# Kernel tuning notes

Hardware: AMD Instinct MI355X
Metric: run time of the kernel (lower is better)

## Reference

```python
import jax, jax.numpy as jnp
from jax import lax

D_MODEL = 1024
BATCH = 16
SEQ = 256
DEPTH = 4
DEC_BATCH = 4
DEC_SEQ = 4096
PAST_LEN = 512

GRID_W = 64
D_MIX = D_MODEL
N_DIR = 2
RW_HEADS = 4
RW_HEAD = 64
RW_W = RW_HEADS * RW_HEAD
RW_DECAY_RANK = 64
RW_A_RANK = 64
RW_GATE_RANK = 128
RW_GN_EPS = 64e-5
RW_IN = 3 * RW_W + N_DIR * RW_DECAY_RANK + N_DIR * RW_A_RANK + RW_GATE_RANK
MLA_HEADS = 8
MLA_NOPE = 64
MLA_ROPE = 32
MLA_V = 64
MLA_Q_RANK = 256
MLA_KV_RANK = 128
MLA_SCALE = (MLA_NOPE + MLA_ROPE) ** -0.5
ROPE_BASE = 10000.0
ROPE_AXIS_PAIRS = MLA_ROPE // 4
Q_BLOCK = 128
GM_GROUPS = 4
GM_GROUP_W = 64
GM_W = GM_GROUPS * GM_GROUP_W
CHUNK = 128
N_IN = RW_IN + MLA_Q_RANK + MLA_KV_RANK + MLA_ROPE + 2 * GM_W
D_FF = -(-8 * D_MODEL // (3 * 256)) * 256
ALPHA = (2 * DEPTH) ** 0.25
BETA = (8 * DEPTH) ** -0.25
F32 = jnp.float32


def _layer_norm(x, g, b, eps=1e-5):
    xf = x.astype(F32)
    mu = jnp.mean(xf, -1, keepdims=True)
    var = jnp.mean(jnp.square(xf - mu), -1, keepdims=True)
    return ((xf - mu) * lax.rsqrt(var + eps) * g + b).astype(x.dtype)


def _rms_norm(x, g, eps=1e-6):
    xf = x.astype(F32)
    return (xf * lax.rsqrt(jnp.mean(xf * xf, -1, keepdims=True) + eps) * g).astype(x.dtype)


def _axial_rope_tables(n_tok):
    rows = n_tok // GRID_W
    rr, cc = jnp.meshgrid(jnp.arange(rows), jnp.arange(GRID_W), indexing='ij')
    rr = rr.reshape(-1).astype(F32)
    cc = cc.reshape(-1).astype(F32)
    inv = ROPE_BASE ** (-jnp.arange(ROPE_AXIS_PAIRS, dtype=F32) / ROPE_AXIS_PAIRS)
    ang = jnp.concatenate([rr[:, None] * inv, cc[:, None] * inv], -1)
    return jnp.cos(ang), jnp.sin(ang)


def _apply_rope(x, cos, sin):
    half = x.shape[-1] // 2
    x1 = x[..., :half].astype(F32)
    x2 = x[..., half:].astype(F32)
    return jnp.concatenate([x1 * cos - x2 * sin, x1 * sin + x2 * cos], -1).astype(x.dtype)


def _centred_conv3(z, w):
    zp = jnp.pad(z, ((0, 0), (1, 1), (0, 0)))
    return zp[:, :-2] * w[0] + zp[:, 1:-1] * w[1] + zp[:, 2:] * w[2]


def _adaln(cond, w, b):
    return jnp.einsum('bd,de->be', jax.nn.silu(cond), w) + b


def _split_proj(h, w_in, rw_conv):
    z = jnp.einsum('btd,dn->btn', h, w_in)
    z_rw = _centred_conv3(z[..., :RW_IN], rw_conv)
    o = RW_IN
    zq = z[..., o:o + MLA_Q_RANK]
    o += MLA_Q_RANK
    zkv = z[..., o:o + MLA_KV_RANK]
    o += MLA_KV_RANK
    zkr = z[..., o:o + MLA_ROPE]
    o += MLA_ROPE
    zu = z[..., o:o + GM_W]
    zv = z[..., o + GM_W:o + 2 * GM_W]
    return z_rw, zq, zkv, zkr, zu, zv


def _rwkv7_bidir(z, s0, p):
    B, T, _ = z.shape
    H, N = RW_HEADS, RW_HEAD
    r = z[..., :RW_W]
    k = z[..., RW_W:2 * RW_W]
    v = z[..., 2 * RW_W:3 * RW_W]
    o = 3 * RW_W
    xw = z[..., o:o + N_DIR * RW_DECAY_RANK].reshape(B, T, N_DIR, RW_DECAY_RANK)
    o += N_DIR * RW_DECAY_RANK
    xa = z[..., o:o + N_DIR * RW_A_RANK].reshape(B, T, N_DIR, RW_A_RANK)
    o += N_DIR * RW_A_RANK
    xg = z[..., o:o + RW_GATE_RANK]
    w_log = -jax.nn.softplus(-(p['rw_w0'] + jnp.einsum('btdr,drc->btdc', jnp.tanh(xw), p['rw_w2']))) - 0.5
    decay = jnp.exp(-jnp.exp(w_log.astype(F32)))
    a = jax.nn.sigmoid(p['rw_a0'] + jnp.einsum('btdr,drc->btdc', xa, p['rw_a2']))
    g = jnp.einsum('btr,rc->btc', jax.nn.sigmoid(xg), p['rw_g2'])
    kk = (k * p['rw_kk']).reshape(B, T, H, N).astype(F32)
    kk = kk * lax.rsqrt(jnp.maximum(jnp.sum(kk * kk, -1, keepdims=True), 1e-24))
    k_d = k[:, :, None, :] * (1 + (a - 1) * p['rw_ka'])

    def per_dir(t):
        return jnp.moveaxis(t.reshape(B, T, N_DIR, H, N).astype(F32), 2, 0)

    def shared(t):
        return jnp.broadcast_to(t.reshape(B, T, H, N).astype(F32), (N_DIR, B, T, H, N))

    def time_major(t):
        return jnp.moveaxis(jnp.stack([t[0], t[1][:, ::-1]]), 2, 0)

    xs = tuple(time_major(t) for t in (shared(r), per_dir(decay), per_dir(k_d), shared(v), shared(kk), per_dir(a)))

    def step(S, inp):
        r_t, w_t, k_t, v_t, kk_t, a_t = inp
        s_kk = jnp.einsum('dbhvk,dbhk->dbhv', S, -kk_t)
        S = S * w_t[..., None, :] + s_kk[..., :, None] * (kk_t * a_t)[..., None, :] + v_t[..., :, None] * k_t[..., None, :]
        return S, jnp.einsum('dbhvk,dbhk->dbhv', S, r_t)

    s_fin, out = lax.scan(step, s0.astype(F32), xs)
    out = jnp.moveaxis(out, 0, 2)
    y = out[0] + out[1][:, ::-1]
    mu = jnp.mean(y, -1, keepdims=True)
    var = jnp.mean(jnp.square(y - mu), -1, keepdims=True)
    y = ((y - mu) * lax.rsqrt(var + RW_GN_EPS)).reshape(B, T, RW_W) * p['rw_gn_g'] + p['rw_gn_b']
    rk = jnp.sum(r.reshape(B, T, 1, H, N) * k_d.reshape(B, T, N_DIR, H, N) * p['rw_rk'], axis=(2, 4))[..., None]
    bonus = (rk * v.reshape(B, T, H, N)).reshape(B, T, RW_W).astype(F32)
    return ((y + bonus) * g).astype(z.dtype), s_fin


def _mla_qk(zq, zkv, zkr, p):
    B, T, _ = zq.shape
    q = jnp.einsum('btr,rn->btn', _rms_norm(zq, p['mla_q_norm']), p['mla_q_up'])
    q = q.reshape(B, T, MLA_HEADS, MLA_NOPE + MLA_ROPE)
    ckv = _rms_norm(zkv, p['mla_kv_norm'])
    return q[..., :MLA_NOPE], q[..., MLA_NOPE:], ckv, zkr


def _mla_expand(ckv, kv_up):
    B, T, _ = ckv.shape
    kv = jnp.einsum('btr,rn->btn', ckv, kv_up).reshape(B, T, MLA_HEADS, MLA_NOPE + MLA_V)
    return kv[..., :MLA_NOPE], kv[..., MLA_NOPE:]


def _mla_attend(q_nope, q_rope, k_nope, k_rope, v):
    B, Tq, H, _ = q_nope.shape
    nb = Tq // Q_BLOCK
    qn = jnp.swapaxes(q_nope.reshape(B, nb, Q_BLOCK, H, MLA_NOPE), 0, 1)
    qr = jnp.swapaxes(q_rope.reshape(B, nb, Q_BLOCK, H, MLA_ROPE), 0, 1)

    def block(args):
        qn_i, qr_i = args
        s = jnp.einsum('bqhd,bkhd->bhqk', qn_i, k_nope) + jnp.einsum('bqhr,bkr->bhqk', qr_i, k_rope)
        prob = jax.nn.softmax(s.astype(F32) * MLA_SCALE, axis=-1).astype(v.dtype)
        return jnp.einsum('bhqk,bkhd->bqhd', prob, v)

    o = lax.map(block, (qn, qr))
    return jnp.swapaxes(o, 0, 1).reshape(B, Tq, H * MLA_V)


def _chunk_mlp(zu, zv, p):
    B, T, _ = zu.shape
    u = jax.nn.gelu(zu)
    vf = jax.nn.gelu(zv).reshape(B, T, GM_GROUPS, GM_GROUP_W).astype(F32)
    mu = jnp.mean(vf, -1, keepdims=True)
    var = jnp.mean(jnp.square(vf - mu), -1, keepdims=True)
    vn = ((vf - mu) * lax.rsqrt(var + 1e-5)).reshape(B, T, GM_W) * p['gm_norm_g'] + p['gm_norm_b']
    vc = vn.astype(zu.dtype).reshape(B, T // CHUNK, CHUNK, GM_GROUPS, GM_GROUP_W)
    s = jnp.einsum('gpq,bnqgc->bnpgc', p['gm_ws'], vc) + p['gm_bs'].T[:, :, None]
    return u * s.reshape(B, T, GM_W)


def _swiglu(h, w_in, w_out):
    gu = jnp.einsum('btd,df->btf', h, w_in)
    return jnp.einsum('btf,fd->btd', jax.nn.silu(gu[..., :D_FF]) * gu[..., D_FF:], w_out)


def _trunk_layer(x, mod, p, s0, rope, ctx):
    shift1, scale1, gate1, shift2, scale2, gate2 = jnp.split(mod[:, None, :], 6, axis=-1)
    h = x * (1 + scale1) + shift1
    z_rw, zq, zkv, zkr, zu, zv = _split_proj(h, p['w_in'], p['rw_conv'])
    y_rw, s_fin = _rwkv7_bidir(z_rw, s0, p)
    q_nope, q_rope, ckv, krope = _mla_qk(zq, zkv, zkr, p)
    k_nope, v = _mla_expand(ckv, p['mla_kv_up'])
    k_rope = krope
    if rope is not None:
        cos, sin = rope
        q_rope = _apply_rope(q_rope, cos[:, None, :], sin[:, None, :])
        k_rope = _apply_rope(krope, cos, sin)
    if ctx is not None:
        ckv_c, krope_c = ctx
        k_nope_c, v_c = _mla_expand(ckv_c, p['mla_kv_up'])
        k_nope = jnp.concatenate([k_nope, k_nope_c], 1)
        k_rope = jnp.concatenate([k_rope, krope_c], 1)
        v = jnp.concatenate([v, v_c], 1)
    y_mla = _mla_attend(q_nope, q_rope, k_nope, k_rope, v)
    y_gm = _chunk_mlp(zu, zv, p)
    mix = jnp.einsum('btm,md->btd', jnp.concatenate([y_rw, y_mla, y_gm], -1), p['w_out'])
    x = _layer_norm(ALPHA * x + gate1 * mix, p['ln1_g'], p['ln1_b'])
    ff = _swiglu(x * (1 + scale2) + shift2, p['ffn_w_in'], p['ffn_w_out'])
    x = _layer_norm(ALPHA * x + gate2 * ff, p['ln2_g'], p['ln2_b'])
    return x, ckv, krope, s_fin


def setup_inputs(seed: int = 0) -> dict:
    key = jax.random.key(seed)
    ks = iter(jax.random.split(key, 48))
    L = DEPTH

    def nrm(shape, std):
        return std * jax.random.normal(next(ks), shape, F32)

    def gain(shape):
        return 1.0 + nrm(shape, 0.05)

    return {
        'x_prompt': nrm((BATCH, SEQ, D_MODEL), 1.0),
        'x_sample': nrm((DEC_BATCH, DEC_SEQ, D_MODEL), 1.0),
        'cache_ckv': nrm((DEC_BATCH, L, PAST_LEN, MLA_KV_RANK), 1.0),
        'cache_krope': nrm((DEC_BATCH, L, PAST_LEN, MLA_ROPE), 1.0),
        'state_rwkv': nrm((DEC_BATCH, L, N_DIR, RW_HEADS, RW_HEAD, RW_HEAD), 0.5),
        'c': nrm((DEC_BATCH, D_MODEL), 1.0),
        'c_ctx': nrm((D_MODEL,), 1.0),
        'ada_w': nrm((L, D_MODEL, 6 * D_MODEL), 0.5 * D_MODEL ** -0.5),
        'ada_b': nrm((L, 6 * D_MODEL), 0.02),
        'w_in': nrm((L, D_MODEL, N_IN), D_MODEL ** -0.5),
        'rw_conv': jnp.array([0.25, 0.5, 0.25], F32)[None, :, None] + nrm((L, 3, RW_IN), 0.05),
        'rw_w0': jax.random.uniform(next(ks), (L, N_DIR, RW_W), F32, -6.0, -1.0),
        'rw_w2': nrm((L, N_DIR, RW_DECAY_RANK, RW_W), 0.1 * RW_DECAY_RANK ** -0.5),
        'rw_a0': nrm((L, N_DIR, RW_W), 0.1),
        'rw_a2': nrm((L, N_DIR, RW_A_RANK, RW_W), 0.1 * RW_A_RANK ** -0.5),
        'rw_g2': nrm((L, RW_GATE_RANK, RW_W), RW_GATE_RANK ** -0.5),
        'rw_kk': 0.85 + nrm((L, RW_W), 0.05),
        'rw_ka': gain((L, RW_W)),
# ... rest of the reference not shown
```

## Files before the change

kernel.hip:

```cpp
#include <hip/hip_runtime.h>
#include <hip/hip_cooperative_groups.h>
#include <cstdint>
#include <cstdio>
namespace cg = cooperative_groups;

typedef unsigned short bf16_t;
typedef short bf16x8 __attribute__((ext_vector_type(8)));
typedef float f32x4 __attribute__((ext_vector_type(4)));
typedef float f32x2 __attribute__((ext_vector_type(2)));
typedef float f32x16 __attribute__((ext_vector_type(16)));
typedef unsigned u32x4 __attribute__((ext_vector_type(4)));
typedef unsigned u32x2 __attribute__((ext_vector_type(2)));

#define M_ALL 20480
#define M_CTX 4096
#define DM 1024
#define NIN 2080
#define DFF 2816
#define ALPHA_F 1.6817928305074290f
#define QSCALE (0.10206207261596575f * 1.4426950408889634f)
#define LAS __attribute__((address_space(3)))

#define ZQ 1152
#define ZKV 1408
#define ZKR 1536
#define ZU 1568
#define ZV 1824

#define LDS_STRIDE 72
#define TILE_BYTES (128 * LDS_STRIDE * 2)
#define RS_OFF (4 * TILE_BYTES)
#define SMEM_BYTES (RS_OFF + 1024)

struct P {
    const float *x_prompt, *x_sample, *cache_ckv, *cache_krope, *state_rwkv, *c, *c_ctx, *ada_w, *ada_b, *w_in, *rw_conv, *rw_w0, *rw_w2,
        *rw_a0, *rw_a2, *rw_g2, *rw_kk, *rw_ka, *rw_rk, *rw_gn_g, *rw_gn_b, *q_norm, *q_up, *kv_norm, *kv_up, *gm_g, *gm_b, *gm_ws, *gm_bs,
        *w_out, *ln1_g, *ln1_b, *ffn_in, *ffn_out, *ln2_g, *ln2_b;
    float* out;
    unsigned* bar; int* ctr; float* mod; float* ropeC; float* ropeS; bf16_t* CkvB;
    bf16_t *WtIn, *WtQ, *WtKVn, *WtKV, *WtOut, *WtF1, *WtF2, *WsB, *W2t, *A2t, *G2t;
    bf16_t *Z, *RKV, *Ee, *Aa, *Gg, *Qb, *Kb, *Kc, *Vt, *Vtc, *hbmix, *hidden;
    float* ydir;
};


struct Args { const float* in[36]; float* out; char* ws; };
typedef const __attribute__((address_space(4))) char* kargp_t;
constexpr size_t al256(size_t x) { return (x + 255) & ~(size_t)255; }
constexpr size_t OFF_BAR = 0;
constexpr size_t OFF_CTR = OFF_BAR + 16384;
constexpr size_t OFF_MOD = OFF_CTR + 4096;
constexpr size_t OFF_ROPEC = OFF_MOD + al256((size_t)4 * 5 * 6144 * 4);
constexpr size_t OFF_ROPES = OFF_ROPEC + 65536 * 4;
constexpr size_t OFF_CKVB = OFF_ROPES + 65536 * 4;
constexpr size_t OFF_WTIN = OFF_CKVB + (size_t)4 * 2048 * 128 * 2;
constexpr size_t OFF_WTQ = OFF_WTIN + (size_t)2176 * 1024 * 2;
constexpr size_t OFF_WTKVN = OFF_WTQ + (size_t)768 * 256 * 2;
constexpr size_t OFF_WTKV = OFF_WTKVN + (size_t)1024 * 128 * 2;
constexpr size_t OFF_WTOUT = OFF_WTKV + (size_t)1024 * 128 * 2;
constexpr size_t OFF_WTF1 = OFF_WTOUT + (size_t)1024 * 1024 * 2;
constexpr size_t OFF_WTF2 = OFF_WTF1 + (size_t)5632 * 1024 * 2;
constexpr size_t OFF_WSB = OFF_WTF2 + (size_t)1024 * DFF * 2;
constexpr size_t OFF_W2T = OFF_WSB + (size_t)65536 * 2;
constexpr size_t OFF_A2T = OFF_W2T + (size_t)2 * 256 * 64 * 2;
constexpr size_t OFF_G2T = OFF_A2T + (size_t)2 * 256 * 64 * 2;
constexpr size_t OFF_Z = OFF_G2T + (size_t)256 * 128 * 2;
constexpr size_t OFF_HIDDEN = OFF_Z;
constexpr size_t OFF_RKV = OFF_Z + al256((size_t)M_ALL * NIN * 2);
constexpr size_t OFF_EE = OFF_RKV + (size_t)M_ALL * 768 * 2;
constexpr size_t OFF_AA = OFF_EE + (size_t)2 * M_ALL * 256 * 2;
constexpr size_t OFF_GG = OFF_AA + (size_t)2 * M_ALL * 256 * 2;
constexpr size_t OFF_QB = OFF_GG + (size_t)M_ALL * 256 * 2;
constexpr size_t OFF_KB = OFF_QB + (size_t)M_ALL * 768 * 2;
constexpr size_t OFF_KC = OFF_KB + (size_t)M_ALL * 768 * 2;
constexpr size_t OFF_VT = OFF_KC + (size_t)2048 * 768 * 2;
constexpr size_t OFF_VTC = OFF_VT + (size_t)M_ALL * 512 * 2;
constexpr size_t OFF_YDIR = OFF_VTC + (size_t)2048 * 512 * 2;
constexpr size_t OFF_HBMIX = OFF_YDIR + (size_t)2 * M_ALL * 256 * 4;
constexpr size_t WS_TOTAL = OFF_HBMIX + (size_t)M_ALL * DM * 2;
static_assert(OFF_RKV + (size_t)M_ALL * 768 * 2 - OFF_HIDDEN >= (size_t)M_ALL * DFF * 2, "hidden overlay");

__device__ __forceinline__ P getP(kargp_t& kp) {
    asm volatile("" : "+s"(kp));
    typedef const float* const __attribute__((address_space(4)))* inp_t;
    inp_t in = (inp_t)kp;
    P p;
    p.x_prompt = in[0]; p.x_sample = in[1]; p.cache_ckv = in[2]; p.cache_krope = in[3]; p.state_rwkv = in[4]; p.c = in[5]; p.c_ctx = in[6];
    p.ada_w = in[7]; p.ada_b = in[8]; p.w_in = in[9]; p.rw_conv = in[10]; p.rw_w0 = in[11]; p.rw_w2 = in[12]; p.rw_a0 = in[13]; p.rw_a2 = in[14];
    p.rw_g2 = in[15]; p.rw_kk = in[16]; p.rw_ka = in[17]; p.rw_rk = in[18]; p.rw_gn_g = in[19]; p.rw_gn_b = in[20]; p.q_norm = in[21]; p.q_up = in[22];
    p.kv_norm = in[23]; p.kv_up = in[24]; p.gm_g = in[25]; p.gm_b = in[26]; p.gm_ws = in[27]; p.gm_bs = in[28]; p.w_out = in[29]; p.ln1_g = in[30];
    p.ln1_b = in[31]; p.ffn_in = in[32]; p.ffn_out = in[33]; p.ln2_g = in[34]; p.ln2_b = in[35];
    p.out = (float*)in[36]; char* ws = (char*)in[37];
    p.bar = (unsigned*)(ws + OFF_BAR); p.ctr = (int*)(ws + OFF_CTR); p.mod = (float*)(ws + OFF_MOD); p.ropeC = (float*)(ws + OFF_ROPEC); p.ropeS = (float*)(ws + OFF_ROPES);
    p.CkvB = (bf16_t*)(ws + OFF_CKVB); p.WtIn = (bf16_t*)(ws + OFF_WTIN); p.WtQ = (bf16_t*)(ws + OFF_WTQ); p.WtKVn = (bf16_t*)(ws + OFF_WTKVN); p.WtKV = (bf16_t*)(ws + OFF_WTKV);
    p.WtOut = (bf16_t*)(ws + OFF_WTOUT); p.WtF1 = (bf16_t*)(ws + OFF_WTF1); p.WtF2 = (bf16_t*)(ws + OFF_WTF2); p.WsB = (bf16_t*)(ws + OFF_WSB); p.W2t = (bf16_t*)(ws + OFF_W2T);
    p.A2t = (bf16_t*)(ws + OFF_A2T); p.G2t = (bf16_t*)(ws + OFF_G2T); p.Z = (bf16_t*)(ws + OFF_Z); p.RKV = (bf16_t*)(ws + OFF_RKV); p.Ee = (bf16_t*)(ws + OFF_EE); p.Aa = (bf16_t*)(ws + OFF_AA);
    p.Gg = (bf16_t*)(ws + OFF_GG); p.Qb = (bf16_t*)(ws + OFF_QB); p.Kb = (bf16_t*)(ws + OFF_KB); p.Kc = (bf16_t*)(ws + OFF_KC); p.Vt = (bf16_t*)(ws + OFF_VT); p.Vtc = (bf16_t*)(ws + OFF_VTC);
    p.hbmix = (bf16_t*)(ws + OFF_HBMIX); p.hidden = (bf16_t*)(ws + OFF_HIDDEN); p.ydir = (float*)(ws + OFF_YDIR);
    return p;
}

__device__ __forceinline__ float bf2f(bf16_t b) { return __uint_as_float(((unsigned)b) << 16); }
__device__ __forceinline__ unsigned pack2(float lo, float hi) { unsigned r; asm("v_cvt_pk_bf16_f32 %0, %1, %2" : "=v"(r) : "v"(lo), "v"(hi)); return r; }
__device__ __forceinline__ bf16_t f2bf(float f) { return (bf16_t)(pack2(f, 0.f) & 0xffffu); }
__device__ __forceinline__ float lo_bf(unsigned w) { return __uint_as_float(w << 16); }
__device__ __forceinline__ float hi_bf(unsigned w) { return __uint_as_float(w & 0xffff0000u); }
__device__ __forceinline__ float sigmoidf_(float x) { return 1.0f / (1.0f + __expf(-x)); }
__device__ __forceinline__ float tanhf_(float x) { float e = __expf(2.0f * x); return 1.0f - 2.0f / (e + 1.0f); }
__device__ __forceinline__ float geluf_(float x) { return 0.5f * x * (1.0f + tanhf_(0.7978845608028654f * (x + 0.044715f * x * x * x))); }
template <int CTRL> __device__ __forceinline__ float dpp_add(float x) {
    int y = __builtin_amdgcn_update_dpp(0, __float_as_int(x), CTRL, 0xf, 0xf, false);
    return x + __int_as_float(y);
}
__device__ __forceinline__ float red4(float x) { x = dpp_add<0xB1>(x); x = dpp_add<0x4E>(x); return x; }
__device__ __forceinline__ float red8(float x) { x = red4(x); x = dpp_add<0x141>(x); return x; }
__device__ __forceinline__ float red16(float x) { x = red8(x); x = dpp_add<0x140>(x); return x; }
__device__ __forceinline__ int opaque_tid() { int t = threadIdx.x; asm volatile("" : "+v"(t)); return t; }
__device__ __forceinline__ int modrow_of(int row) { return row < M_CTX ? 0 : 1 + ((row - M_CTX) >> 12); }

#define XB_TMO 128
#define XB_XCNT(j) (256 + 64 * (j))
#define XB_XSUB(j) (1280 + 64 * (j))
#define XB_XGEN(j) (2304 + 64 * (j))
#define XB_TOP 3328
#define XB_TOPGEN 3392
#define XCD_BAR_WORDS 3456
#define XB_SPIN_CAP (1u << 22)
__device__ __forceinline__ unsigned xb_ld(unsigned* p) { return __hip_atomic_load(p, __ATOMIC_RELAXED, __HIP_MEMORY_SCOPE_AGENT); }
__device__ __forceinline__ unsigned xb_add(unsigned* p, unsigned v) { return __hip_atomic_fetch_add(p, v, __ATOMIC_RELAXED, __HIP_MEMORY_SCOPE_AGENT); }
__device__ __forceinline__ unsigned xb_xcc_id() { return (unsigned)__builtin_amdgcn_s_getreg((3 << 11) | 20) & 0xFu; }
#define XB_SPIN(cond, bar) do { unsigned _sp = 0; while (cond) { __builtin_amdgcn_s_sleep(1); \
    if ((++_sp & 255u) == 0u) { if (xb_ld(&(bar)[XB_TMO])) break; if (_sp > XB_SPIN_CAP) { atomicAdd(&(bar)[XB_TMO], 1u); break; } } } } while (0)
struct XcdBarrier { unsigned* bar; unsigned x; volatile LAS unsigned* st; };
__device__ __forceinline__ XcdBarrier xcd_barrier_post(unsigned* bar, volatile LAS unsigned* st) {
    XcdBarrier b; b.bar = bar; b.x = xb_xcc_id(); b.st = st;
    if (threadIdx.x == 0) (void)xb_add(&bar[XB_XCNT(b.x)], 1u);
    return b;
}
__device__ __forceinline__ void xcd_barrier_complete(unsigned* bar, unsigned x, unsigned& nloc, unsigned& nx) {
    const unsigned G = gridDim.x * gridDim.y * gridDim.z;
    unsigned sum, cnt, mine, sp = 0u;
    for (;;) {
        sum = 0u; cnt = 0u; mine = 0u;
#pragma unroll
        for (unsigned j = 0; j < 16; ++j) { const unsigned c = xb_ld(&bar[XB_XCNT(j)]); sum += c; cnt += (c > 0u) ? 1u : 0u; mine = (j == x) ? c : mine; }
        if (sum == G) break;
        __builtin_amdgcn_s_sleep(1);
        if ((++sp & 255u) == 0u) { if (xb_ld(&bar[XB_TMO])) break; if (sp > XB_SPIN_CAP) { atomicAdd(&bar[XB_TMO], 1u); break; } }
    }
    nloc = mine > 0u ? mine : 1u; nx = cnt > 0u ? cnt : 1u;
}
__device__ __forceinline__ void xcd_barrier(const XcdBarrier& b) {
    asm volatile("s_waitcnt vmcnt(0)" ::: "memory");
    __syncthreads();
    if (threadIdx.x == 0) {
        unsigned* bar = b.bar;
        __builtin_amdgcn_s_waitcnt(0);
        unsigned nloc = b.st[0], nx = b.st[1];
        if (nloc == 0u) { xcd_barrier_complete(bar, b.x, nloc, nx); b.st[0] = nloc; b.st[1] = nx; }
        const unsigned old = xb_add(&bar[XB_XSUB(b.x)], 1u);
        const unsigned gen = old / nloc;
        if (old + 1u == (gen + 1u) * nloc) {
            __builtin_amdgcn_fence(__ATOMIC_RELEASE, "agent");
            asm volatile("s_waitcnt vmcnt(0)" ::: "memory");
            const unsigned og = xb_add(&bar[XB_TOP], 1u);
            const unsigned tg = og / nx;
            if (og + 1u == (tg + 1u) * nx) xb_add(&bar[XB_TOPGEN], 1u);
            else XB_SPIN(xb_ld(&bar[XB_TOPGEN]) == tg, bar);
            __builtin_amdgcn_fence(__ATOMIC_ACQUIRE, "agent");
            xb_add(&bar[XB_XGEN(b.x)], 1u);
            asm volatile("s_waitcnt vmcnt(0)" ::: "memory");
        } else {
            XB_SPIN(xb_ld(&bar[XB_XGEN(b.x)]) == gen, bar);
            __builtin_amdgcn_fence(__ATOMIC_ACQUIRE, "agent");
            asm volatile("s_waitcnt vmcnt(0)" ::: "memory");
        }
    }
    __syncthreads();
}

template <class Epi>
__device__ __forceinline__ void gemm128(const bf16_t* __restrict__ A, int lda, const bf16_t* __restrict__ B, int ldb, int K, char* smem, const Epi& epi) {
    const int tid = opaque_tid(), lane = tid & 63, wid = tid >> 6, wr = wid >> 1, wc = wid & 1, fr = lane & 15, fq = lane >> 4;
    f32x4 acc[4][4];
#pragma unroll
    for (int m = 0; m < 4; ++m)
#pragma unroll
        for (int n = 0; n < 4; ++n) acc[m][n] = (f32x4){0.f, 0.f, 0.f, 0.f};
    const int crow = tid >> 3, ckc = tid & 7;
    const bf16_t* ap = A + (size_t)crow * lda + ckc * 8;
    const bf16_t* bp = B + (size_t)crow * ldb + ckc * 8;
// ... 330 lines not shown
        const float rsv = rsqrtf(ss * (1.0f / 128.0f) + 1e-6f);
        const float x1 = bf2f(zr[ZKR + (li & 15)]), x2 = bf2f(zr[ZKR + 16 + (li & 15)]);
        float val;
        if (row < M_CTX) {
            const int b = row >> 8, t = row & 255; const size_t o = ((size_t)(b * 4 + l) * 256 + t);
            const f32x4 g = *(const f32x4*)(p.kv_norm + l * 128 + li * 4);
            *(f32x4*)(p.out + 20971520 + o * 128 + li * 4) = (f32x4){z0 * rsv * g[0], z1 * rsv * g[1], z2 * rsv * g[2], z3 * rsv * g[3]};
            val = li < 16 ? x1 : x2;
            p.out[20971520 + 2097152 + o * 32 + li] = val;
        } else {
            const int t = (row - M_CTX) & 4095; const float cv = p.ropeC[t * 16 + (li & 15)], sv = p.ropeS[t * 16 + (li & 15)];
            val = li < 16 ? x1 * cv - x2 * sv : x1 * sv + x2 * cv;
        }
        const bf16_t bv = f2bf(val);
#pragma unroll
        for (int h = 0; h < 8; ++h) p.Kb[(size_t)row * 768 + h * 96 + 64 + li] = bv;
    } else {
        const int r = (u - 2560) * 8 + sub; const int b = r >> 9, t = r & 511;
        const bf16_t bv = f2bf(p.cache_krope[((size_t)(b * 4 + l) * 512 + t) * 32 + li]);
#pragma unroll
        for (int h = 0; h < 8; ++h) p.Kc[(size_t)r * 768 + h * 96 + 64 + li] = bv;
    }
}
__device__ __forceinline__ void gmlp_unit(const P& p, int l, int u, char* smem) {
    const int tid = opaque_tid(), lane = tid & 63, wid = tid >> 6, fr = lane & 15, fq = lane >> 4;
    const int R0 = (u >> 2) * 128, g = u & 3;
    bf16_t* VnT = (bf16_t*)smem;
    {
        const int tok = tid >> 1, half = tid & 1; const bf16_t* zp = p.Z + (size_t)(R0 + tok) * NIN + ZV + g * 64 + half * 32;
        float x[32];
#pragma unroll
        for (int i = 0; i < 4; ++i) { const u32x4 w = *(const u32x4*)(zp + i * 8);
#pragma unroll
            for (int q = 0; q < 4; ++q) { x[i * 8 + 2 * q] = geluf_(lo_bf(w[q])); x[i * 8 + 2 * q + 1] = geluf_(hi_bf(w[q])); } }
        float s = 0.f;
#pragma unroll
        for (int i = 0; i < 32; ++i) s += x[i];
        s = dpp_add<0xB1>(s); const float mu = s * (1.0f / 64.0f);
        float q2 = 0.f;
#pragma unroll
        for (int i = 0; i < 32; ++i) { const float d = x[i] - mu; q2 += d * d; }
        q2 = dpp_add<0xB1>(q2); const float rstd = rsqrtf(q2 * (1.0f / 64.0f) + 1e-5f);
        const float* gg = p.gm_g + l * 256 + g * 64 + half * 32; const float* gb = p.gm_b + l * 256 + g * 64 + half * 32;
#pragma unroll
        for (int i = 0; i < 32; ++i) VnT[(half * 32 + i) * 136 + tok] = f2bf((x[i] - mu) * rstd * gg[i] + gb[i]);
    }
    __syncthreads();
    f32x4 acc[2][4];
#pragma unroll
    for (int m = 0; m < 2; ++m)
#pragma unroll
        for (int n = 0; n < 4; ++n) acc[m][n] = (f32x4){0.f, 0.f, 0.f, 0.f};
    const bf16_t* Wg = p.WsB + g * 128 * 128;
#pragma unroll
    for (int ks = 0; ks < 4; ++ks) {
        bf16x8 af[2], bfr[4];
#pragma unroll
        for (int m = 0; m < 2; ++m) af[m] = *(const bf16x8*)(Wg + (wid * 32 + m * 16 + fr) * 128 + ks * 32 + fq * 8);
#pragma unroll
        for (int n = 0; n < 4; ++n) bfr[n] = *(const bf16x8*)(VnT + (n * 16 + fr) * 136 + ks * 32 + fq * 8);
#pragma unroll
        for (int m = 0; m < 2; ++m)
#pragma unroll
            for (int n = 0; n < 4; ++n) acc[m][n] = __builtin_amdgcn_mfma_f32_16x16x32_bf16(af[m], bfr[n], acc[m][n], 0, 0, 0);
    }
#pragma unroll
    for (int m = 0; m < 2; ++m)
#pragma unroll
        for (int j = 0; j < 4; ++j) {
            const int pp = wid * 32 + m * 16 + fq * 4 + j; const float bs = p.gm_bs[l * 512 + g * 128 + pp];
#pragma unroll
            for (int n = 0; n < 4; ++n) { const int c = n * 16 + fr;
                const float uu = geluf_(bf2f(p.Z[(size_t)(R0 + pp) * NIN + ZU + g * 64 + c]));
                p.hbmix[(size_t)(R0 + pp) * DM + 768 + g * 64 + c] = f2bf(uu * (acc[m][n][j] + bs)); }
        }
    __syncthreads();
}

__device__ __forceinline__ void scan_unit(const P& p, int l, int u, char* smem) {
    const int tid = opaque_tid(), lane = tid & 63, wid = tid >> 6;
    int b, T, row0; const bool lat = u < 128;
    if (lat) { b = u >> 5; T = 4096; row0 = M_CTX + b * 4096; } else { b = (u - 128) >> 5; T = 256; row0 = b * 256; }
    const int h = (u >> 3) & 3, d = (u >> 2) & 1, rsl = u & 3;
    float* W = (float*)smem; float* NKK = W + 2048; float* KKA = NKK + 2048; float* KD = KKA + 2048; float* RR = KD + 2048; float* VS = RR + 2048; float* OUT = VS + 512;
    const int rl = lane >> 4, kq = lane & 15; const int r16 = wid * 4 + rl; const int row = rsl * 16 + r16;
    f32x4 S = (f32x4){0.f, 0.f, 0.f, 0.f};
    const size_t stoff = ((((size_t)b * 4 + l) * 2 + d) * 4 + h) * 4096 + row * 64 + kq * 4;
    if (lat) S = *(const f32x4*)(p.state_rwkv + stoff);
    const int tok = tid >> 3, cg8 = tid & 7;
    float kkp[8], kap[8];
#pragma unroll
    for (int i = 0; i < 8; ++i) { kkp[i] = p.rw_kk[l * 256 + h * 64 + cg8 * 8 + i]; kap[i] = p.rw_ka[l * 256 + h * 64 + cg8 * 8 + i]; }
    const int nch = T >> 5;
    u32x4 r8, k8, e8, a8, v8;
    int grow;
    {
        const int sidx = tok; const int t = d ? T - 1 - sidx : sidx; grow = row0 + t;
        r8 = *(const u32x4*)(p.RKV + (size_t)grow * 768 + h * 64 + cg8 * 8);
        k8 = *(const u32x4*)(p.RKV + (size_t)grow * 768 + 256 + h * 64 + cg8 * 8);
        v8 = *(const u32x4*)(p.RKV + (size_t)grow * 768 + 512 + h * 64 + rsl * 16 + (cg8 & 1) * 8);
        e8 = *(const u32x4*)(p.Ee + ((size_t)d * M_ALL + grow) * 256 + h * 64 + cg8 * 8);
        a8 = *(const u32x4*)(p.Aa + ((size_t)d * M_ALL + grow) * 256 + h * 64 + cg8 * 8);
    }
    for (int ch = 0; ch < nch; ++ch) {
        {
            float kf[8], kkv[8], rf[8], ef[8], af[8];
#pragma unroll
            for (int q = 0; q < 4; ++q) { kf[2 * q] = lo_bf(k8[q]); kf[2 * q + 1] = hi_bf(k8[q]); rf[2 * q] = lo_bf(r8[q]); rf[2 * q + 1] = hi_bf(r8[q]);
                ef[2 * q] = lo_bf(e8[q]); ef[2 * q + 1] = hi_bf(e8[q]); af[2 * q] = lo_bf(a8[q]); af[2 * q + 1] = hi_bf(a8[q]); }
            float ss = 0.f;
#pragma unroll
            for (int i = 0; i < 8; ++i) { kkv[i] = kf[i] * kkp[i]; ss += kkv[i] * kkv[i]; }
            ss = red8(ss);
            const float inv = rsqrtf(fmaxf(ss, 1e-24f));
            f32x4 o0, o1; const int base = tok * 64 + cg8 * 8;
#pragma unroll
            for (int i = 0; i < 4; ++i) { o0[i] = __expf(-ef[i]); o1[i] = __expf(-ef[4 + i]); }
            *(f32x4*)(W + base) = o0; *(f32x4*)(W + base + 4) = o1;
#pragma unroll
            for (int i = 0; i < 4; ++i) { o0[i] = -kkv[i] * inv; o1[i] = -kkv[4 + i] * inv; }
            *(f32x4*)(NKK + base) = o0; *(f32x4*)(NKK + base + 4) = o1;
#pragma unroll
            for (int i = 0; i < 4; ++i) { o0[i] = kkv[i] * inv * af[i]; o1[i] = kkv[4 + i] * inv * af[4 + i]; }
            *(f32x4*)(KKA + base) = o0; *(f32x4*)(KKA + base + 4) = o1;
#pragma unroll
            for (int i = 0; i < 4; ++i) { o0[i] = kf[i] * (1.0f + (af[i] - 1.0f) * kap[i]); o1[i] = kf[4 + i] * (1.0f + (af[4 + i] - 1.0f) * kap[4 + i]); }
            *(f32x4*)(KD + base) = o0; *(f32x4*)(KD + base + 4) = o1;
#pragma unroll
            for (int i = 0; i < 4; ++i) { o0[i] = rf[i]; o1[i] = rf[4 + i]; }
            *(f32x4*)(RR + base) = o0; *(f32x4*)(RR + base + 4) = o1;
            if (cg8 < 2) {
#pragma unroll
                for (int q = 0; q < 4; ++q) { VS[tok * 16 + cg8 * 8 + 2 * q] = lo_bf(v8[q]); VS[tok * 16 + cg8 * 8 + 2 * q + 1] = hi_bf(v8[q]); }
            }
        }
        __syncthreads();
        const int grow_cur = grow;
        if (ch + 1 < nch) {
            const int sidx = (ch + 1) * 32 + tok; const int t = d ? T - 1 - sidx : sidx; grow = row0 + t;
            r8 = *(const u32x4*)(p.RKV + (size_t)grow * 768 + h * 64 + cg8 * 8);
            k8 = *(const u32x4*)(p.RKV + (size_t)grow * 768 + 256 + h * 64 + cg8 * 8);
            v8 = *(const u32x4*)(p.RKV + (size_t)grow * 768 + 512 + h * 64 + rsl * 16 + (cg8 & 1) * 8);
            e8 = *(const u32x4*)(p.Ee + ((size_t)d * M_ALL + grow) * 256 + h * 64 + cg8 * 8);
            a8 = *(const u32x4*)(p.Aa + ((size_t)d * M_ALL + grow) * 256 + h * 64 + cg8 * 8);
        }
#pragma unroll 4
        for (int s = 0; s < 32; ++s) {
            const f32x4 w = *(const f32x4*)(W + s * 64 + kq * 4), nk = *(const f32x4*)(NKK + s * 64 + kq * 4), ka = *(const f32x4*)(KKA + s * 64 + kq * 4),
                        kd = *(const f32x4*)(KD + s * 64 + kq * 4), rr = *(const f32x4*)(RR + s * 64 + kq * 4);
            const float v = VS[s * 16 + r16];
            float pd = S[0] * nk[0] + S[1] * nk[1] + S[2] * nk[2] + S[3] * nk[3];
            pd = red16(pd);
#pragma unroll
            for (int i = 0; i < 4; ++i) S[i] = fmaf(S[i], w[i], fmaf(pd, ka[i], v * kd[i]));
            float o = S[0] * rr[0] + S[1] * rr[1] + S[2] * rr[2] + S[3] * rr[3];
            o = red16(o);
            if (kq == 0) OUT[s * 16 + r16] = o;
        }
        __syncthreads();
        {
            const int rr2 = cg8 * 2; const f32x2 ov = *(const f32x2*)(OUT + tok * 16 + rr2);
            *(f32x2*)(p.ydir + ((size_t)d * M_ALL + grow_cur) * 256 + h * 64 + rsl * 16 + rr2) = ov;
        }
    }
    if (!lat) *(f32x4*)(p.out + 20971520 + 2097152 + 524288 + stoff) = S;
    __syncthreads();
}

#define KS_STRIDE 104
#define VS_STRIDE 72
#define KS_BYTES (64 * KS_STRIDE * 2)
#define ATT_STAGE (KS_BYTES + 64 * VS_STRIDE * 2)
__device__ __forceinline__ void attn_unit(const P& p, int u, char* smem) {
    const int tid = opaque_tid(), lane = tid & 63, wid = tid >> 6, q = lane & 31, hf = lane >> 5;
    int b, h, qt, qrow0, krow0, nown, ntot, Tv; size_t vbase, vcbase = 0; int kcrow0 = 0;
    if (u < 1024) { b = u >> 8; h = (u >> 5) & 7; qt = u & 31; krow0 = M_CTX + b * 4096; qrow0 = krow0 + qt * 128; nown = 64; ntot = 72; Tv = 4096;
        vbase = 2097152 + (size_t)(b * 8 + h) * 64 * 4096; kcrow0 = b * 512; vcbase = (size_t)(b * 8 + h) * 64 * 512; }
    else { const int v = u - 1024; b = v >> 4; h = (v >> 1) & 7; qt = v & 1; krow0 = b * 256; qrow0 = krow0 + qt * 128; nown = 4; ntot = 4; Tv = 256; vbase = (size_t)(b * 8 + h) * 64 * 256; }
    bf16x8 qf[6];
    { const bf16_t* qp = p.Qb + (size_t)(qrow0 + wid * 32 + q) * 768 + h * 96 + hf * 8;
#pragma unroll
      for (int ks = 0; ks < 6; ++ks) qf[ks] = *(const bf16x8*)(qp + ks * 16); }
    f32x16 oT[2];
#pragma unroll
    for (int i = 0; i < 16; ++i) { oT[0][i] = 0.f; oT[1][i] = 0.f; }
    float mrun = -1e30f, lrun = 0.f;
    u32x4 rk[3], rv[2];
    int krow[3], kc[3];
#pragma unroll
    for (int i = 0; i < 3; ++i) { const int c = tid + 256 * i; krow[i] = c / 12; kc[i] = c % 12; }
    const int vdv0 = tid >> 3, vkc = tid & 7;
#define ATT_LOAD(kt) do { const bf16_t* kptr; const bf16_t* vptr; int vstr; \
        if ((kt) < nown) { kptr = p.Kb + (size_t)(krow0 + (kt) * 64) * 768 + h * 96; vptr = p.Vt + vbase + (kt) * 64; vstr = Tv; } \
        else { kptr = p.Kc + (size_t)(kcrow0 + ((kt) - nown) * 64) * 768 + h * 96; vptr = p.Vtc + vcbase + ((kt) - nown) * 64; vstr = 512; } \
        _Pragma("unroll") for (int i = 0; i < 3; ++i) rk[i] = *(const u32x4*)(kptr + (size_t)krow[i] * 768 + kc[i] * 8); \
        _Pragma("unroll") for (int i = 0; i < 2; ++i) rv[i] = *(const u32x4*)(vptr + (size_t)(vdv0 + 32 * i) * vstr + vkc * 8); } while (0)
#define ATT_STORE(buf) do { char* Ks_ = smem + (buf) * ATT_STAGE; char* Vs_ = Ks_ + KS_BYTES; \
        _Pragma("unroll") for (int i = 0; i < 3; ++i) *(u32x4*)(Ks_ + (krow[i] * KS_STRIDE + kc[i] * 8) * 2) = rk[i]; \
        _Pragma("unroll") for (int i = 0; i < 2; ++i) *(u32x4*)(Vs_ + ((vdv0 + 32 * i) * VS_STRIDE + vkc * 8) * 2) = rv[i]; } while (0)
    ATT_LOAD(0); ATT_STORE(0);
    __syncthreads();
    for (int kt = 0; kt < ntot; ++kt) {
        const bool more = kt + 1 < ntot;
        if (more) ATT_LOAD(kt + 1);
        const char* Ks = smem + (kt & 1) * ATT_STAGE; const char* Vs = Ks + KS_BYTES;
        f32x16 sT[2];
#pragma unroll
        for (int i = 0; i < 16; ++i) { sT[0][i] = 0.f; sT[1][i] = 0.f; }
#pragma unroll
        for (int kb = 0; kb < 2; ++kb)
#pragma unroll
            for (int ks = 0; ks < 6; ++ks) { const bf16x8 kf = *(const bf16x8*)(Ks + ((kb * 32 + q) * KS_STRIDE + ks * 16 + hf * 8) * 2);
                sT[kb] = __builtin_amdgcn_mfma_f32_32x32x16_bf16(kf, qf[ks], sT[kb], 0, 0, 0); }
        float mx = sT[0][0];
#pragma unroll
        for (int i = 1; i < 16; ++i) mx = fmaxf(mx, sT[0][i]);
#pragma unroll
        for (int i = 0; i < 16; ++i) mx = fmaxf(mx, sT[1][i]);
        mx = fmaxf(mx, __shfl_xor(mx, 32));
        const float mnew = fmaxf(mrun, mx); const float alpha = exp2f(mrun - mnew); mrun = mnew;
        float psum = 0.f; bf16x8 pf[2][2];
#pragma unroll
        for (int kb = 0; kb < 2; ++kb)
#pragma unroll
            for (int s = 0; s < 2; ++s) { float e[8];
#pragma unroll
                for (int j = 0; j < 8; ++j) { e[j] = exp2f(sT[kb][8 * s + j] - mnew); psum += e[j]; }
                u32x4 w; w.x = pack2(e[0], e[1]); w.y = pack2(e[2], e[3]); w.z = pack2(e[4], e[5]); w.w = pack2(e[6], e[7]);
                pf[kb][s] = __builtin_bit_cast(bf16x8, w); }
        lrun = lrun * alpha + psum;
#pragma unroll
        for (int i = 0; i < 16; ++i) { oT[0][i] *= alpha; oT[1][i] *= alpha; }
#pragma unroll
        for (int kb = 0; kb < 2; ++kb)
#pragma unroll
            for (int s = 0; s < 2; ++s)
#pragma unroll
                for (int db = 0; db < 2; ++db) {
                    const char* vp = Vs + ((db * 32 + q) * VS_STRIDE + kb * 32 + 16 * s + 4 * hf) * 2;
                    const u32x2 lo = *(const u32x2*)vp, hi = *(const u32x2*)(vp + 16);
                    const u32x4 w = (u32x4){lo.x, lo.y, hi.x, hi.y};
                    oT[db] = __builtin_amdgcn_mfma_f32_32x32x16_bf16(__builtin_bit_cast(bf16x8, w), pf[kb][s], oT[db], 0, 0, 0);
                }
        if (more) ATT_STORE((kt + 1) & 1);
        __syncthreads();
    }
    const float lt = lrun + __shfl_xor(lrun, 32); const float inv = 1.0f / lt;
    bf16_t* op = p.hbmix + (size_t)(qrow0 + wid * 32 + q) * DM + 256 + h * 64;
#pragma unroll
    for (int db = 0; db < 2; ++db)
#pragma unroll
        for (int g = 0; g < 4; ++g) { u32x2 w; w.x = pack2(oT[db][4 * g] * inv, oT[db][4 * g + 1] * inv); w.y = pack2(oT[db][4 * g + 2] * inv, oT[db][4 * g + 3] * inv);
            *(u32x2*)(op + db * 32 + 8 * g + 4 * hf) = w; }
}

__device__ __forceinline__ void rwcomb_phase(const P& p, int l) {
    const int tid = opaque_tid(), lane = tid & 63, wid = tid >> 6; const int c = lane * 4;
    const f32x4 gng = *(const f32x4*)(p.rw_gn_g + l * 256 + c), gnb = *(const f32x4*)(p.rw_gn_b + l * 256 + c), kap = *(const f32x4*)(p.rw_ka + l * 256 + c), rkp = *(const f32x4*)(p.rw_rk + l * 256 + c);
    for (int row = blockIdx.x * 4 + wid; row < M_ALL; row += gridDim.x * 4) {
        const f32x4 y0 = *(const f32x4*)(p.ydir + (size_t)row * 256 + c), y1 = *(const f32x4*)(p.ydir + ((size_t)M_ALL + row) * 256 + c);
        f32x4 y = y0 + y1;
        float s = (y[0] + y[1]) + (y[2] + y[3]); s = red16(s); const float mu = s * (1.0f / 64.0f);
        const f32x4 dd = y - mu; float q2 = (dd[0] * dd[0] + dd[1] * dd[1]) + (dd[2] * dd[2] + dd[3] * dd[3]); q2 = red16(q2);
        const float rstd = rsqrtf(q2 * (1.0f / 64.0f) + 64e-5f);
        const f32x4 yn = dd * rstd * gng + gnb;
        const u32x2 rw = *(const u32x2*)(p.RKV + (size_t)row * 768 + c), kw = *(const u32x2*)(p.RKV + (size_t)row * 768 + 256 + c), vw = *(const u32x2*)(p.RKV + (size_t)row * 768 + 512 + c);
        const u32x2 a0w = *(const u32x2*)(p.Aa + (size_t)row * 256 + c), a1w = *(const u32x2*)(p.Aa + ((size_t)M_ALL + row) * 256 + c), gw = *(const u32x2*)(p.Gg + (size_t)row * 256 + c);
        const f32x4 r = (f32x4){lo_bf(rw.x), hi_bf(rw.x), lo_bf(rw.y), hi_bf(rw.y)}, k = (f32x4){lo_bf(kw.x), hi_bf(kw.x), lo_bf(kw.y), hi_bf(kw.y)}, v = (f32x4){lo_bf(vw.x), hi_bf(vw.x), lo_bf(vw.y), hi_bf(vw.y)};
        const f32x4 a0 = (f32x4){lo_bf(a0w.x), hi_bf(a0w.x), lo_bf(a0w.y), hi_bf(a0w.y)}, a1 = (f32x4){lo_bf(a1w.x), hi_bf(a1w.x), lo_bf(a1w.y), hi_bf(a1w.y)}, gt = (f32x4){lo_bf(gw.x), hi_bf(gw.x), lo_bf(gw.y), hi_bf(gw.y)};
        const f32x4 kds = k * (1.0f + (a0 - 1.0f) * kap) + k * (1.0f + (a1 - 1.0f) * kap);
        const f32x4 t4 = r * kds * rkp; float rk = (t4[0] + t4[1]) + (t4[2] + t4[3]); rk = red16(rk);
        const f32x4 o = (yn + rk * v) * gt;
        u32x2 w; w.x = pack2(o[0], o[1]); w.y = pack2(o[2], o[3]);
        *(u32x2*)(p.hbmix + (size_t)row * DM + c) = w;
    }
}

__global__ void __launch_bounds__(256, 2) mega(Args a_unused) {
    extern __shared__ __attribute__((aligned(16))) char smem[];
    __shared__ uint4 xbw; __shared__ int s_unit;
    kargp_t kp = (kargp_t)__builtin_amdgcn_kernarg_segment_ptr();
    const int tid = threadIdx.x; const int G = gridDim.x;
    if (tid == 0) xbw = make_uint4(0u, 0u, 0u, 0u);
    __syncthreads();
    XcdBarrier xb;
    { const P p = getP(kp); xb = xcd_barrier_post(p.bar, (volatile LAS unsigned*)&xbw); }
    for (int u = blockIdx.x; u < 384 + NCONV + 272; u += G) {
        if (u < 384) { const P p = getP(kp); ada_unit(p, u, smem); } else if (u < 384 + NCONV) { const P p = getP(kp); conv_unit(p, 0, u - 384, smem); } else { const P p = getP(kp); misc0_unit(p, u - 384 - NCONV); }
    }
    cg::this_grid().sync();
    { const P p = getP(kp); ln_phase(p, 0, 0); }
    xcd_barrier(xb);
    float* rs = (float*)(smem + RS_OFF);
#pragma unroll 1
    for (int l = 0; l < 4; ++l) {
        for (int u = blockIdx.x; u < 160 * 17; u += G) { const P p = getP(kp); const int mt = u / 17, nt = u % 17;
            EpiZ e{p.Z, mt * 128, nt * 128};
            gemm128(p.hbmix + (size_t)mt * 128 * DM, DM, p.WtIn + (size_t)nt * 128 * DM, DM, DM, smem, e); }
        xcd_barrier(xb);
        for (;;) {
            { const P pc = getP(kp); if (tid == 0) s_unit = atomicAdd(&pc.ctr[l * 2], 1); }
            __syncthreads(); int u = s_unit; __syncthreads();
            if (u >= 320 + 960 + 1408 + 2816 + 640) break;
            if (u < 320) { const P p = getP(kp); rwprep_unit(p, l, u, smem); continue; }
            u -= 320;
            if (u < 960) { const P p = getP(kp); const int mt = u / 6, nt = u % 6;
                rowscale128(p.Z, mt * 128, ZQ, 256, 1e-6f, rs);
                EpiQ e{p.Qb, rs, p.ropeC, p.ropeS, mt * 128, nt * 128};
                gemm128(p.Z + (size_t)mt * 128 * NIN + ZQ, NIN, p.WtQ + (size_t)nt * 128 * 256, 256, 256, smem, e); __syncthreads(); continue; }
            u -= 960;
            if (u < 1280) { const P p = getP(kp); const int mt = u >> 3, nt = u & 7; const int R0 = mt * 128; const bool latr = R0 >= M_CTX;
                rowscale128(p.Z, R0, ZKV, 128, 1e-6f, rs);
                EpiKV e{latr ? p.Kb + (size_t)M_CTX * 768 : p.Kb, p.Vt, rs, latr ? R0 - M_CTX : R0, nt * 128, latr ? 12 : 8, latr ? (size_t)2097152 : (size_t)0};
                gemm128(p.Z + (size_t)R0 * NIN + ZKV, NIN, p.WtKVn + (size_t)nt * 128 * 128, 128, 128, smem, e); __syncthreads(); continue; }
            u -= 1280;
            if (u < 128) { const P p = getP(kp); const int mt = u >> 3, nt = u & 7;
                EpiKV e{p.Kc, p.Vtc, nullptr, mt * 128, nt * 128, 9, (size_t)0};
                gemm128(p.CkvB + ((size_t)l * 2048 + mt * 128) * 128, 128, p.WtKV + (size_t)nt * 128 * 128, 128, 128, smem, e); continue; }
            u -= 128;
            if (u < 2816) { const P p = getP(kp); small_unit(p, l, u); continue; }
            u -= 2816;
            { const P p = getP(kp); gmlp_unit(p, l, u, smem); }
        }
        xcd_barrier(xb);
        for (;;) {
            { const P pc = getP(kp); if (tid == 0) s_unit = atomicAdd(&pc.ctr[l * 2 + 1], 1); }
            __syncthreads(); int u = s_unit; __syncthreads();
            if (u >= 640 + 1280) break;
            if (u < 640) { const P p = getP(kp); scan_unit(p, l, u, smem); } else { const P p = getP(kp); attn_unit(p, u - 640, smem); }
        }
        xcd_barrier(xb);
        { const P p = getP(kp); rwcomb_phase(p, l); }
        xcd_barrier(xb);
        for (int u = blockIdx.x; u < 160 * 8; u += G) { const P p = getP(kp); const int mt = u >> 3, nt = u & 7;
            EpiRes e{p.out, p.mod + ((size_t)l * 5 + modrow_of(mt * 128)) * 6144 + 2048, mt * 128, nt * 128};
            gemm128(p.hbmix + (size_t)mt * 128 * DM, DM, p.WtOut + (size_t)nt * 128 * DM, DM, DM, smem, e); }
        xcd_barrier(xb);
        { const P p = getP(kp); ln_phase(p, l, 1); }
        xcd_barrier(xb);
        for (int u = blockIdx.x; u < 160 * 44; u += G) { const P p = getP(kp); const int mt = u / 44, nt = u % 44;
            EpiSwi e{p.hidden, mt * 128, nt * 128};
            gemm128(p.hbmix + (size_t)mt * 128 * DM, DM, p.WtF1 + (size_t)nt * 128 * DM, DM, DM, smem, e); }
        xcd_barrier(xb);
        for (int u = blockIdx.x; u < 160 * 8; u += G) { const P p = getP(kp); const int mt = u >> 3, nt = u & 7;
            EpiRes e{p.out, p.mod + ((size_t)l * 5 + modrow_of(mt * 128)) * 6144 + 5120, mt * 128, nt * 128};
            gemm128(p.hidden + (size_t)mt * 128 * DFF, DFF, p.WtF2 + (size_t)nt * 128 * DFF, DFF, DFF, smem, e); }
        xcd_barrier(xb);
        { const P p = getP(kp); ln_phase(p, l, 2); }
        if (l < 3) { for (int u = blockIdx.x; u < NCONV; u += G) { const P p = getP(kp); conv_unit(p, l + 1, u, smem); } }
        xcd_barrier(xb);
    }
}

extern "C" void kernel_launch(void* const* d_in, const int* in_sizes, int n_in, void* d_out, int out_size, void* d_ws, size_t ws_size, hipStream_t stream) {
    static int grid_blocks = 0;
    if (!grid_blocks) {
        int dev = 0, cus = 0, per_cu = 0;
        (void)hipGetDevice(&dev);
        (void)hipDeviceGetAttribute(&cus, hipDeviceAttributeMultiprocessorCount, dev);
        (void)hipFuncSetAttribute((const void*)mega, hipFuncAttributeMaxDynamicSharedMemorySize, SMEM_BYTES);
        (void)hipOccupancyMaxActiveBlocksPerMultiprocessor(&per_cu, (const void*)mega, 256, SMEM_BYTES);
        if (per_cu > 2) per_cu = 2;
        if (per_cu < 1) per_cu = 1;
        grid_blocks = cus * per_cu;
    }
    if (WS_TOTAL > ws_size) { fprintf(stderr, "kernel_launch: workspace too small: need %zu have %zu\n", (size_t)WS_TOTAL, ws_size); return; }
    Args a{};
    for (int i = 0; i < 36; ++i) a.in[i] = (const float*)d_in[i];
    a.out = (float*)d_out; a.ws = (char*)d_ws;
    (void)hipMemsetAsync((char*)d_ws + OFF_BAR, 0, 16384 + 4096, stream);
    void* args[] = {&a};
    hipError_t e = hipLaunchCooperativeKernel((const void*)mega, dim3(grid_blocks), dim3(256), args, SMEM_BYTES, stream);
    if (e != hipSuccess) fprintf(stderr, "cooperative launch failed: %s (grid %d)\n", hipGetErrorString(e), grid_blocks);
}
```

Baseline: 8.643 ms.

## Software-pipeline RWKV scan LDS loads, defer reductions, skip softmax rescale, use fast intrinsics

Inside the RWKV scan loop, LDS operands are now prefetched three steps ahead in a ring of registers. The per-step output reduction (red16 plus a conditional store) is replaced by writing partial sums to LDS and reducing them after the chunk, and the global store of each chunk's output is deferred into the next iteration. In flash attention, the accumulator rescale is skipped when no running max changed, and exp2/sigmoid/tanh use raw hardware exp2 and rcp intrinsics. The change also adds DUP_P* repeat macros (default 1) plus probe ifdefs for timing experiments, and it enlarges the scan's LDS scratch and the ctr indexing. Risks include extra register pressure and reduced precision from the rcp intrinsic.

Result: faster. 8.273 ms (-4.3%).

```diff
diff --git a/kernel.hip b/kernel.hip
--- a/kernel.hip
+++ b/kernel.hip
@@ -20,6 +20,15 @@
 #define ALPHA_F 1.6817928305074290f
 #define QSCALE (0.10206207261596575f * 1.4426950408889634f)
 #define LAS __attribute__((address_space(3)))
+#ifndef DUP_P2
+#define DUP_P2 1
+#endif
+#ifndef DUP_P3
+#define DUP_P3 1
+#endif
+#ifndef DUP_P5
+#define DUP_P5 1
+#endif
 
 #define ZQ 1152
 #define ZKV 1408
@@ -30,7 +39,7 @@
 #define LDS_STRIDE 72
 #define TILE_BYTES (128 * LDS_STRIDE * 2)
 #define RS_OFF (4 * TILE_BYTES)
-#define SMEM_BYTES (RS_OFF + 1024)
+#define SMEM_BYTES (RS_OFF + 3072)
 
 struct P {
     const float *x_prompt, *x_sample, *cache_ckv, *cache_krope, *state_rwkv, *c, *c_ctx, *ada_w, *ada_b, *w_in, *rw_conv, *rw_w0, *rw_w2,
@@ -105,8 +114,8 @@
 __device__ __forceinline__ bf16_t f2bf(float f) { return (bf16_t)(pack2(f, 0.f) & 0xffffu); }
 __device__ __forceinline__ float lo_bf(unsigned w) { return __uint_as_float(w << 16); }
 __device__ __forceinline__ float hi_bf(unsigned w) { return __uint_as_float(w & 0xffff0000u); }
-__device__ __forceinline__ float sigmoidf_(float x) { return 1.0f / (1.0f + __expf(-x)); }
-__device__ __forceinline__ float tanhf_(float x) { float e = __expf(2.0f * x); return 1.0f - 2.0f / (e + 1.0f); }
+__device__ __forceinline__ float sigmoidf_(float x) { return __builtin_amdgcn_rcpf(1.0f + __builtin_amdgcn_exp2f(-1.4426950408889634f * x)); }
+__device__ __forceinline__ float tanhf_(float x) { float e = __builtin_amdgcn_exp2f(2.8853900817779268f * x); return 1.0f - 2.0f * __builtin_amdgcn_rcpf(e + 1.0f); }
 __device__ __forceinline__ float geluf_(float x) { return 0.5f * x * (1.0f + tanhf_(0.7978845608028654f * (x + 0.044715f * x * x * x))); }
 template <int CTRL> __device__ __forceinline__ float dpp_add(float x) {
     int y = __builtin_amdgcn_update_dpp(0, __float_as_int(x), CTRL, 0xf, 0xf, false);
@@ -603,7 +612,7 @@
     int b, T, row0; const bool lat = u < 128;
     if (lat) { b = u >> 5; T = 4096; row0 = M_CTX + b * 4096; } else { b = (u - 128) >> 5; T = 256; row0 = b * 256; }
     const int h = (u >> 3) & 3, d = (u >> 2) & 1, rsl = u & 3;
-    float* W = (float*)smem; float* NKK = W + 2048; float* KKA = NKK + 2048; float* KD = KKA + 2048; float* RR = KD + 2048; float* VS = RR + 2048; float* OUT = VS + 512;
+    float* W = (float*)smem; float* NKK = W + 2048; float* KKA = NKK + 2048; float* KD = KKA + 2048; float* RR = KD + 2048; float* VS = RR + 2048; float* OUTP = VS + 512;
     const int rl = lane >> 4, kq = lane & 15; const int r16 = wid * 4 + rl; const int row = rsl * 16 + r16;
     f32x4 S = (f32x4){0.f, 0.f, 0.f, 0.f};
     const size_t stoff = ((((size_t)b * 4 + l) * 2 + d) * 4 + h) * 4096 + row * 64 + kq * 4;
@@ -614,7 +623,7 @@
     for (int i = 0; i < 8; ++i) { kkp[i] = p.rw_kk[l * 256 + h * 64 + cg8 * 8 + i]; kap[i] = p.rw_ka[l * 256 + h * 64 + cg8 * 8 + i]; }
     const int nch = T >> 5;
     u32x4 r8, k8, e8, a8, v8;
-    int grow;
+    int grow, grow_prev = 0; f32x2 oreg = (f32x2){0.f, 0.f};
     {
         const int sidx = tok; const int t = d ? T - 1 - sidx : sidx; grow = row0 + t;
         r8 = *(const u32x4*)(p.RKV + (size_t)grow * 768 + h * 64 + cg8 * 8);
@@ -656,7 +665,8 @@
             }
         }
         __syncthreads();
-        const int grow_cur = grow;
+        if (ch > 0) *(f32x2*)(p.ydir + ((size_t)d * M_ALL + grow_prev) * 256 + h * 64 + rsl * 16 + cg8 * 2) = oreg;
+        grow_prev = grow;
         if (ch + 1 < nch) {
             const int sidx = (ch + 1) * 32 + tok; const int t = d ? T - 1 - sidx : sidx; grow = row0 + t;
             r8 = *(const u32x4*)(p.RKV + (size_t)grow * 768 + h * 64 + cg8 * 8);
@@ -665,25 +675,34 @@
             e8 = *(const u32x4*)(p.Ee + ((size_t)d * M_ALL + grow) * 256 + h * 64 + cg8 * 8);
             a8 = *(const u32x4*)(p.Aa + ((size_t)d * M_ALL + grow) * 256 + h * 64 + cg8 * 8);
         }
-#pragma unroll 4
-        for (int s = 0; s < 32; ++s) {
-            const f32x4 w = *(const f32x4*)(W + s * 64 + kq * 4), nk = *(const f32x4*)(NKK + s * 64 + kq * 4), ka = *(const f32x4*)(KKA + s * 64 + kq * 4),
-                        kd = *(const f32x4*)(KD + s * 64 + kq * 4), rr = *(const f32x4*)(RR + s * 64 + kq * 4);
-            const float v = VS[s * 16 + r16];
-            float pd = S[0] * nk[0] + S[1] * nk[1] + S[2] * nk[2] + S[3] * nk[3];
-            pd = red16(pd);
-#pragma unroll
-            for (int i = 0; i < 4; ++i) S[i] = fmaf(S[i], w[i], fmaf(pd, ka[i], v * kd[i]));
-            float o = S[0] * rr[0] + S[1] * rr[1] + S[2] * rr[2] + S[3] * rr[3];
-            o = red16(o);
-            if (kq == 0) OUT[s * 16 + r16] = o;
+        {
+            const float* Wq = W + kq * 4; const float* NKq = NKK + kq * 4; const float* KAq = KKA + kq * 4; const float* KDq = KD + kq * 4; const float* RRq = RR + kq * 4; const float* VSq = VS + r16;
+            float* OPq = OUTP + r16 * 16 + kq;
+            f32x4 wv[4], nkv[4], kav[4], kdv[4], rrv[4]; float vv[4];
+#define SCAN_LD(slot, st) do { wv[slot] = *(const f32x4*)(Wq + (st) * 64); nkv[slot] = *(const f32x4*)(NKq + (st) * 64); kav[slot] = *(const f32x4*)(KAq + (st) * 64); \
+        kdv[slot] = *(const f32x4*)(KDq + (st) * 64); rrv[slot] = *(const f32x4*)(RRq + (st) * 64); vv[slot] = VSq[(st) * 16]; } while (0)
+            SCAN_LD(0, 0); SCAN_LD(1, 1); SCAN_LD(2, 2);
+#pragma unroll
+            for (int s = 0; s < 32; ++s) {
+                if (s + 3 < 32) SCAN_LD((s + 3) & 3, s + 3);
+                const f32x4 w = wv[s & 3], nk = nkv[s & 3], ka = kav[s & 3], kd = kdv[s & 3], rr = rrv[s & 3]; const float v = vv[s & 3];
+                float pd = fmaf(S[1], nk[1], S[0] * nk[0]) + fmaf(S[3], nk[3], S[2] * nk[2]);
+                pd = red16(pd);
+#pragma unroll
+                for (int i = 0; i < 4; ++i) S[i] = fmaf(S[i], w[i], fmaf(pd, ka[i], v * kd[i]));
+                OPq[s * 256] = fmaf(S[1], rr[1], S[0] * rr[0]) + fmaf(S[3], rr[3], S[2] * rr[2]);
+            }
         }
         __syncthreads();
         {
-            const int rr2 = cg8 * 2; const f32x2 ov = *(const f32x2*)(OUT + tok * 16 + rr2);
-            *(f32x2*)(p.ydir + ((size_t)d * M_ALL + grow_cur) * 256 + h * 64 + rsl * 16 + rr2) = ov;
-        }
-    }
+            const float* op = OUTP + (tok * 16 + cg8 * 2) * 16;
+            f32x4 a0 = *(const f32x4*)(op), a1 = *(const f32x4*)(op + 4), a2 = *(const f32x4*)(op + 8), a3 = *(const f32x4*)(op + 12);
+            f32x4 b0 = *(const f32x4*)(op + 16), b1 = *(const f32x4*)(op + 20), b2 = *(const f32x4*)(op + 24), b3 = *(const f32x4*)(op + 28);
+            a0 = (a0 + a1) + (a2 + a3); b0 = (b0 + b1) + (b2 + b3);
+            oreg = (f32x2){(a0[0] + a0[1]) + (a0[2] + a0[3]), (b0[0] + b0[1]) + (b0[2] + b0[3])};
+        }
+    }
+    *(f32x2*)(p.ydir + ((size_t)d * M_ALL + grow_prev) * 256 + h * 64 + rsl * 16 + cg8 * 2) = oreg;
     if (!lat) *(f32x4*)(p.out + 20971520 + 2097152 + 524288 + stoff) = S;
     __syncthreads();
 }
@@ -739,19 +758,21 @@
 #pragma unroll
         for (int i = 0; i < 16; ++i) mx = fmaxf(mx, sT[1][i]);
         mx = fmaxf(mx, __shfl_xor(mx, 32));
-        const float mnew = fmaxf(mrun, mx); const float alpha = exp2f(mrun - mnew); mrun = mnew;
+        const float mnew = fmaxf(mrun, mx); const float alpha = __builtin_amdgcn_exp2f(mrun - mnew); const bool resc = __any(mnew > mrun); mrun = mnew;
         float psum = 0.f; bf16x8 pf[2][2];
 #pragma unroll
         for (int kb = 0; kb < 2; ++kb)
 #pragma unroll
             for (int s = 0; s < 2; ++s) { float e[8];
 #pragma unroll
-                for (int j = 0; j < 8; ++j) { e[j] = exp2f(sT[kb][8 * s + j] - mnew); psum += e[j]; }
+                for (int j = 0; j < 8; ++j) { e[j] = __builtin_amdgcn_exp2f(sT[kb][8 * s + j] - mnew); psum += e[j]; }
                 u32x4 w; w.x = pack2(e[0], e[1]); w.y = pack2(e[2], e[3]); w.z = pack2(e[4], e[5]); w.w = pack2(e[6], e[7]);
                 pf[kb][s] = __builtin_bit_cast(bf16x8, w); }
         lrun = lrun * alpha + psum;
-#pragma unroll
-        for (int i = 0; i < 16; ++i) { oT[0][i] *= alpha; oT[1][i] *= alpha; }
+        if (resc) {
+#pragma unroll
+            for (int i = 0; i < 16; ++i) { oT[0][i] *= alpha; oT[1][i] *= alpha; }
+        }
 #pragma unroll
         for (int kb = 0; kb < 2; ++kb)
 #pragma unroll
@@ -819,8 +840,9 @@
             EpiZ e{p.Z, mt * 128, nt * 128};
             gemm128(p.hbmix + (size_t)mt * 128 * DM, DM, p.WtIn + (size_t)nt * 128 * DM, DM, DM, smem, e); }
         xcd_barrier(xb);
+        for (int rep2 = 0; rep2 < DUP_P2; ++rep2) {
         for (;;) {
-            { const P pc = getP(kp); if (tid == 0) s_unit = atomicAdd(&pc.ctr[l * 2], 1); }
+            { const P pc = getP(kp); if (tid == 0) s_unit = atomicAdd(&pc.ctr[l * 4 + 0 + 2 * rep2], 1); }
             __syncthreads(); int u = s_unit; __syncthreads();
             if (u >= 320 + 960 + 1408 + 2816 + 640) break;
             if (u < 320) { const P p = getP(kp); rwprep_unit(p, l, u, smem); continue; }
@@ -844,13 +866,22 @@
             { const P p = getP(kp); gmlp_unit(p, l, u, smem); }
         }
         xcd_barrier(xb);
+        }
+        for (int rep3 = 0; rep3 < DUP_P3; ++rep3) {
         for (;;) {
-            { const P pc = getP(kp); if (tid == 0) s_unit = atomicAdd(&pc.ctr[l * 2 + 1], 1); }
+            { const P pc = getP(kp); if (tid == 0) s_unit = atomicAdd(&pc.ctr[l * 4 + 1 + 2 * rep3], 1); }
             __syncthreads(); int u = s_unit; __syncthreads();
             if (u >= 640 + 1280) break;
+#ifdef PROBE_SCAN_ONLY
+            if (rep3 == 1 && u >= 640) break;
+#endif
+#ifdef PROBE_ATTN_ONLY
+            if (rep3 == 1 && u < 640) continue;
+#endif
             if (u < 640) { const P p = getP(kp); scan_unit(p, l, u, smem); } else { const P p = getP(kp); attn_unit(p, u - 640, smem); }
         }
         xcd_barrier(xb);
+        }
         { const P p = getP(kp); rwcomb_phase(p, l); }
         xcd_barrier(xb);
         for (int u = blockIdx.x; u < 160 * 8; u += G) { const P p = getP(kp); const int mt = u >> 3, nt = u & 7;
@@ -859,6 +890,7 @@
         xcd_barrier(xb);
         { const P p = getP(kp); ln_phase(p, l, 1); }
         xcd_barrier(xb);
+        for (int rep5 = 0; rep5 < DUP_P5; ++rep5)
         for (int u = blockIdx.x; u < 160 * 44; u += G) { const P p = getP(kp); const int mt = u / 44, nt = u % 44;
             EpiSwi e{p.hidden, mt * 128, nt * 128};
             gemm128(p.hbmix + (size_t)mt * 128 * DM, DM, p.WtF1 + (size_t)nt * 128 * DM, DM, DM, smem, e); }
```
